# Optimization experiments

Hardware: AMD Instinct MI355X
Metric: run time of the kernel (lower is better)

The kernel has to match this reference:

```python
"""Hybrid decoder trunk: DEPTH layers, each with four parallel token-mixer head groups and a SwiGLU FFN.

Every sub-layer uses sandwich RMSNorm. One combined input projection feeds all mixers:
  A  chunked causal spatial-gating MLP (gMLP)
  B  Conformer convolution module (causal)
  C  native sparse attention with compressed, selected and sliding-window branches
  D  multi-scale causal pooling mixer
The four outputs are concatenated into one output projection.

Input:  x (BATCH, SEQ, D_MODEL) float32.
Output: (BATCH, SEQ, D_MODEL).
"""
import jax, jax.numpy as jnp
from jax import lax
import numpy as np

D_MODEL = 1024
BATCH = 16
SEQ = 2048
DEPTH = 4

N_MIXERS = 4
GW = D_MODEL // N_MIXERS
HEAD_DIM = 64
SG_HEADS = GW // HEAD_DIM
SG_CHUNK = 128
CONV_WIDTH = 31
NSA_HEADS = GW // HEAD_DIM
CMP_BLOCK = 32
CMP_STRIDE = 16
SLC_BLOCK = 64
SLC_TOPK = 8
WIN = 512
Q_BLOCK = 128
FORCE_BONUS = 1e4
NEG = -1e30
POOL_WINDOWS = (2, 4, 8, 16)
POOL_GROUP = GW // len(POOL_WINDOWS)
FFN_HIDDEN = -(-8 * D_MODEL // (3 * 256)) * 256
RMS_EPS = 1e-6
LN_EPS = 1e-5
IN_SIZES = (GW, GW, GW, GW, GW, 6 * HEAD_DIM, 3 * NSA_HEADS, GW)
IN_COLS = sum(IN_SIZES)


def rmsnorm(x, g):
    xf = x.astype(jnp.float32)
    r = lax.rsqrt(jnp.mean(xf * xf, axis=-1, keepdims=True) + RMS_EPS)
    return (xf * r).astype(x.dtype) * g


def layernorm(x, g, b):
    xf = x.astype(jnp.float32)
    mu = jnp.mean(xf, axis=-1, keepdims=True)
    var = jnp.mean(jnp.square(xf - mu), axis=-1, keepdims=True)
    return ((xf - mu) * lax.rsqrt(var + LN_EPS)).astype(x.dtype) * g + b


def spatial_gating(u, v, ln_g, w_s, b_s):
    B, S, _ = u.shape
    nc = S // SG_CHUNK
    v = layernorm(v, ln_g, jnp.zeros((), v.dtype))
    v = v.reshape(B, nc, SG_CHUNK, SG_HEADS, HEAD_DIM)
    w = jnp.tril(w_s)
    sv = jnp.einsum('hts,bcshd->bcthd', w, v) + b_s.T[None, None, :, :, None]
    return u * sv.reshape(B, S, GW)


def conformer_conv(a, gate, w_dw, b_dw, ln_g, ln_b, w_pw, b_pw):
    h = a * jax.nn.sigmoid(gate)
    h = lax.conv_general_dilated(
        h, w_dw[:, None, :], window_strides=(1,), padding=[(CONV_WIDTH - 1, 0)],
        dimension_numbers=('NWC', 'WIO', 'NWC'), feature_group_count=GW) + b_dw
    h = jax.nn.silu(layernorm(h, ln_g, ln_b))
    return h @ w_pw + b_pw


def nsa_mixer(q, kv, gate_logits, pos_k, pos_v, w1k, w2k, w1v, w2v):
    B, S, _ = q.shape
    H, D = NSA_HEADS, HEAD_DIM
    dt = q.dtype
    q = q.reshape(B, S, H, D) * (D ** -0.5)
    k_c, v_c, k_s, v_s, k_w, v_w = jnp.split(kv, 6, axis=-1)
    pos = np.arange(S)

    n_cmp = (S - CMP_BLOCK) // CMP_STRIDE + 1
    blk_idx = np.arange(n_cmp)[:, None] * CMP_STRIDE + np.arange(CMP_BLOCK)[None, :]

    def compress(t, pe, w1, w2):
        tb = (t[:, blk_idx] + pe).reshape(B, n_cmp, CMP_BLOCK * D)
        return jax.nn.silu(tb @ w1) @ w2

    kc = compress(k_c, pos_k, w1k, w2k)
    vc = compress(v_c, pos_v, w1v, w2v)
    cmp_end = np.arange(n_cmp) * CMP_STRIDE + CMP_BLOCK - 1
    cmask = cmp_end[None, :] <= pos[:, None]
    has_cmp = cmask.any(axis=-1)[:, None]
    s = jnp.einsum('bshd,bcd->bhsc', q, kc).astype(jnp.float32)
    p_cmp = jnp.where(has_cmp, jax.nn.softmax(jnp.where(cmask, s, NEG), axis=-1), 0.0)
    o_cmp = jnp.einsum('bhsc,bcd->bshd', p_cmp.astype(dt), vc)

    n_slc = S // SLC_BLOCK
    c_start = np.arange(n_cmp) * CMP_STRIDE
    j_start = np.arange(n_slc) * SLC_BLOCK
    overlap = ((c_start[:, None] <= j_start[None, :] + SLC_BLOCK - 1)
               & (c_start[:, None] + CMP_BLOCK - 1 >= j_start[None, :])).astype(np.float32)
    imp = jnp.einsum('bhsc,cj->bsj', p_cmp, overlap)
    cur = pos // SLC_BLOCK
    jj = np.arange(n_slc)[None, :]
    valid_blk = j_start[None, :] <= pos[:, None]
    forced = (jj == 0) | (jj == cur[:, None]) | (jj == cur[:, None] - 1)
    score = jnp.where(valid_blk, imp + jnp.where(forced, FORCE_BONUS, 0.0), NEG)
    k_sel = min(SLC_TOPK, n_slc)
    top_val, top_idx = lax.top_k(score, k_sel)
    sel_ok = top_val > NEG / 2

    nb = S // Q_BLOCK
    qb = q.reshape(B, nb, Q_BLOCK, H, D).transpose(1, 0, 2, 3, 4)
    ib = top_idx.reshape(B, nb, Q_BLOCK, k_sel).transpose(1, 0, 2, 3)
    okb = sel_ok.reshape(B, nb, Q_BLOCK, k_sel).transpose(1, 0, 2, 3)
    qposb = jnp.arange(S).reshape(nb, Q_BLOCK)

    def sel_block(args):
        qc, ic, okc, qp = args
        tok = ic[..., None] * SLC_BLOCK + jnp.arange(SLC_BLOCK)
        kg = jax.vmap(lambda t, i: t[i])(k_s, tok)
        vg = jax.vmap(lambda t, i: t[i])(v_s, tok)
        m = okc[..., None] & (tok <= qp[None, :, None, None])
        sc = jnp.einsum('bqhd,bqkld->bhqkl', qc, kg).astype(jnp.float32)
        sc = jnp.where(m[:, None], sc, NEG).reshape(B, H, Q_BLOCK, k_sel * SLC_BLOCK)
        pr = jax.nn.softmax(sc, axis=-1).reshape(B, H, Q_BLOCK, k_sel, SLC_BLOCK)
        return jnp.einsum('bhqkl,bqkld->bqhd', pr.astype(dt), vg)

    o_slc = lax.map(sel_block, (qb, ib, okb, qposb))
    o_slc = o_slc.transpose(1, 0, 2, 3, 4).reshape(B, S, H, D)

    kpad = jnp.pad(k_w, ((0, 0), (WIN, 0), (0, 0)))
    vpad = jnp.pad(v_w, ((0, 0), (WIN, 0), (0, 0)))
    band = np.arange(nb)[:, None] * Q_BLOCK + np.arange(WIN + Q_BLOCK)[None, :]
    kb = kpad[:, band]
    vb = vpad[:, band]
    rel = np.arange(WIN + Q_BLOCK)[None, :] - WIN - np.arange(Q_BLOCK)[:, None]
    wmask = ((rel <= 0) & (rel > -WIN))[None] & ((band - WIN) >= 0)[:, None, :]
    qw = q.reshape(B, nb, Q_BLOCK, H, D)
    sw = jnp.einsum('bnqhd,bnkd->bhnqk', qw, kb).astype(jnp.float32)
    pw = jax.nn.softmax(jnp.where(wmask, sw, NEG), axis=-1)
    o_win = jnp.einsum('bhnqk,bnkd->bnqhd', pw.astype(dt), vb).reshape(B, S, H, D)

    g = jax.nn.sigmoid(gate_logits.reshape(B, S, H, 3))
    o = g[..., 0:1] * o_cmp + g[..., 1:2] * o_slc + g[..., 2:3] * o_win
    return o.reshape(B, S, GW)


def pool_mixer(xd, w_pool, scale):
    B, S, _ = xd.shape
    xf = xd.astype(jnp.float32)
    cs = jnp.pad(jnp.cumsum(xf, axis=1), ((0, 0), (1, 0), (0, 0)))
    t1 = np.arange(1, S + 1)
    outs = []
    for gi, w in enumerate(POOL_WINDOWS):
        sl = slice(gi * POOL_GROUP, (gi + 1) * POOL_GROUP)
        lo = np.maximum(t1 - w, 0)
        cnt = np.minimum(t1, w).astype(np.float32)
        mean = (cs[:, 1:, sl] - cs[:, lo, sl]) / cnt[None, :, None]
        outs.append((mean - xf[..., sl]).astype(xd.dtype) @ w_pool[gi])
    return jnp.concatenate(outs, axis=-1) * scale


def hybrid_layer(x, g_pre_mix, g_post_mix, g_pre_ffn, g_post_ffn, w_in,
                 sg_ln_g, sg_w, sg_b, cv_w, cv_b, cv_ln_g, cv_ln_b, cv_pw, cv_pw_b,
                 cmp_pos_k, cmp_pos_v, cmp_w1_k, cmp_w2_k, cmp_w1_v, cmp_w2_v,
                 pool_w, pool_scale, w_out, ffn_w_gu, ffn_w_down):
    h = rmsnorm(x, g_pre_mix)
    z = h @ w_in
    offs = [int(o) for o in np.cumsum(IN_SIZES)[:-1]]
    a_u, a_v, b_a, b_g, c_q, c_kv, c_gate, d_in = jnp.split(z, offs, axis=-1)
    y_a = spatial_gating(a_u, a_v, sg_ln_g, sg_w, sg_b)
    y_b = conformer_conv(b_a, b_g, cv_w, cv_b, cv_ln_g, cv_ln_b, cv_pw, cv_pw_b)
    y_c = nsa_mixer(c_q, c_kv, c_gate, cmp_pos_k, cmp_pos_v, cmp_w1_k, cmp_w2_k, cmp_w1_v, cmp_w2_v)
    y_d = pool_mixer(d_in, pool_w, pool_scale)
    mix = jnp.concatenate([y_a, y_b, y_c, y_d], axis=-1) @ w_out
    x = x + rmsnorm(mix, g_post_mix)
    h = rmsnorm(x, g_pre_ffn)
    gate, up = jnp.split(h @ ffn_w_gu, 2, axis=-1)
    f = (jax.nn.silu(gate) * up) @ ffn_w_down
    return x + rmsnorm(f, g_post_ffn)


def setup_inputs(seed: int = 0) -> dict:
    key = jax.random.key(seed)
    ks = jax.random.split(key, 32)
    f32 = jnp.float32

    def nrm(k, shape, scale):
        return jax.random.normal(k, shape, f32) * scale

    def gain(k, shape):
        return 1.0 + nrm(k, shape, 0.05)

    L = DEPTH
    return {
        'x': nrm(ks[0], (BATCH, SEQ, D_MODEL), 1.0),
        'g_pre_mix': gain(ks[1], (L, D_MODEL)),
        'g_post_mix': gain(ks[2], (L, D_MODEL)),
        'g_pre_ffn': gain(ks[3], (L, D_MODEL)),
        'g_post_ffn': gain(ks[4], (L, D_MODEL)),
        'w_in': nrm(ks[5], (L, D_MODEL, IN_COLS), D_MODEL ** -0.5),
        'sg_ln_g': gain(ks[6], (L, GW)),
        'sg_w': nrm(ks[7], (L, SG_HEADS, SG_CHUNK, SG_CHUNK), SG_CHUNK ** -0.5),
        'sg_b': 1.0 + nrm(ks[8], (L, SG_HEADS, SG_CHUNK), 0.01),
        'cv_w': nrm(ks[9], (L, CONV_WIDTH, GW), CONV_WIDTH ** -0.5),
        'cv_b': nrm(ks[10], (L, GW), 0.01),
        'cv_ln_g': gain(ks[11], (L, GW)),
        'cv_ln_b': nrm(ks[12], (L, GW), 0.01),
        'cv_pw': nrm(ks[13], (L, GW, GW), GW ** -0.5),
        'cv_pw_b': nrm(ks[14], (L, GW), 0.01),
        'cmp_pos_k': nrm(ks[15], (L, CMP_BLOCK, HEAD_DIM), 0.1),
        'cmp_pos_v': nrm(ks[16], (L, CMP_BLOCK, HEAD_DIM), 0.1),
        'cmp_w1_k': nrm(ks[17], (L, CMP_BLOCK * HEAD_DIM, HEAD_DIM), (CMP_BLOCK * HEAD_DIM) ** -0.5),
        'cmp_w2_k': nrm(ks[18], (L, HEAD_DIM, HEAD_DIM), HEAD_DIM ** -0.5),
        'cmp_w1_v': nrm(ks[19], (L, CMP_BLOCK * HEAD_DIM, HEAD_DIM), (CMP_BLOCK * HEAD_DIM) ** -0.5),
        'cmp_w2_v': nrm(ks[20], (L, HEAD_DIM, HEAD_DIM), HEAD_DIM ** -0.5),
        'pool_w': nrm(ks[21], (L, len(POOL_WINDOWS), POOL_GROUP, POOL_GROUP), POOL_GROUP ** -0.5),
        'pool_scale': gain(ks[22], (L, GW)),
        'w_out': nrm(ks[23], (L, D_MODEL, D_MODEL), D_MODEL ** -0.5),
        'ffn_w_gu': nrm(ks[24], (L, D_MODEL, 2 * FFN_HIDDEN), D_MODEL ** -0.5),
        'ffn_w_down': nrm(ks[25], (L, FFN_HIDDEN, D_MODEL), FFN_HIDDEN ** -0.5),
    }


def reference(x, g_pre_mix, g_post_mix, g_pre_ffn, g_post_ffn, w_in,
              sg_ln_g, sg_w, sg_b, cv_w, cv_b, cv_ln_g, cv_ln_b, cv_pw, cv_pw_b,
              cmp_pos_k, cmp_pos_v, cmp_w1_k, cmp_w2_k, cmp_w1_v, cmp_w2_v,
              pool_w, pool_scale, w_out, ffn_w_gu, ffn_w_down):
    for l in range(DEPTH):
        x = hybrid_layer(x, g_pre_mix[l], g_post_mix[l], g_pre_ffn[l], g_post_ffn[l], w_in[l],
                         sg_ln_g[l], sg_w[l], sg_b[l], cv_w[l], cv_b[l], cv_ln_g[l], cv_ln_b[l],
                         cv_pw[l], cv_pw_b[l], cmp_pos_k[l], cmp_pos_v[l], cmp_w1_k[l], cmp_w2_k[l],
                         cmp_w1_v[l], cmp_w2_v[l], pool_w[l], pool_scale[l], w_out[l],
                         ffn_w_gu[l], ffn_w_down[l])
    return x
```

## Files before the change

### kernel.hip

```cpp
#include <hip/hip_runtime.h>
#include <hip/hip_cooperative_groups.h>
#include <cstdio>
#include <cstdint>
namespace cg = cooperative_groups;
namespace pg8 {
#define PG8_LAS __attribute__((address_space(3)))
typedef unsigned short bf16_t;
typedef short bf16x8 __attribute__((ext_vector_type(8)));
typedef float f32x4 __attribute__((ext_vector_type(4)));
typedef unsigned u32x4 __attribute__((ext_vector_type(4)));
constexpr int BM = 256, BK = 64, HALF = 128, HTB = HALF * BK * 2  , STAGE_BYTES = 8 * HTB, NXCD = 8, WGM = 8;

__host__ __device__ __forceinline__ int lds_byte(int r, int c) { const int st = (r >> 4) * 2 + (c >> 5), rr = r & 15, cc = c & 31, ob = rr * 64 + cc * 2; return st * 1024 + (ob ^ (((ob >> 9) & 1) << 5)); }
__host__ __device__ __forceinline__ void stage_rc(int b, int& R, int& C) { const int st = b / 1024, sb = b % 1024, swz = sb ^ (((sb >> 9) & 1) << 5); R = (st >> 1) * 16 + swz / 64; C = (st & 1) * 32 + (swz % 64) / 2; }
__host__ __device__ __forceinline__ int perm32(int rho) { const int n = rho >> 4, i = rho & 15; return 8 * (i >> 2) + 4 * n + (i & 3); }

struct Unit { int pm, pn; };
struct Gemm { const bf16_t* A; const bf16_t* Bt; int M, N, K; };

struct StaticOrder {
    int nM, nN, nwg, G, c;
    __host__ __device__ void init(int M, int N, int G_, int c_) { nM = M / BM; nN = N / BM; nwg = nM * nN; G = G_; c = c_; }
    __host__ __device__ bool next(int i, Unit& u) const {
        const long L = (long)i * G + c; if (L >= nwg) return false;
// ... 66 lines not shown
#pragma unroll
            for (int m = 0; m < 4; ++m) { bf16_t* rowp = O + (size_t)(row0 + ai * HALF + m * 16) * ldc + col0;
                const float r = rs[row0 + ai * HALF + m * 16];
                float h[8];
#pragma unroll
                for (int n = 0; n < 2; ++n)
#pragma unroll
                    for (int e = 0; e < 4; ++e) { const float g = acc[ai][0][m][n][e] * r, up = acc[ai][1][m][n][e] * r;
                        h[n * 4 + e] = g * __builtin_amdgcn_rcpf(1.0f + __builtin_amdgcn_exp2f(-1.4426950408889634f * g)) * up; }
                u32x4 w; w.x = cvt_pk_bf16(h[0], h[1]); w.y = cvt_pk_bf16(h[2], h[3]); w.z = cvt_pk_bf16(h[4], h[5]); w.w = cvt_pk_bf16(h[6], h[7]);
                *(u32x4*)rowp = w; }
    }
};
struct EpiBf16RS {
    static constexpr bool PERM = true, AFTER_DRAIN = false;
    bf16_t* O; int ldc; const float* rs;
    __device__ __forceinline__ void operator()(const f32x4 (&acc)[2][2][4][2], const Unit& u, int wr, int wc, int fr, int fq) const {
        const int row0 = u.pm * BM + wr * 64 + fr, col0 = u.pn * BM + wc * 32 + 8 * fq;
#pragma unroll
        for (int ai = 0; ai < 2; ++ai)
#pragma unroll
            for (int m = 0; m < 4; ++m) { bf16_t* rowp = O + (size_t)(row0 + ai * HALF + m * 16) * ldc + col0; const float r = rs[row0 + ai * HALF + m * 16];
#pragma unroll
                for (int bj = 0; bj < 2; ++bj) { const f32x4 v0 = acc[ai][bj][m][0] * r, v1 = acc[ai][bj][m][1] * r;
                    u32x4 w; w.x = cvt_pk_bf16(v0[0], v0[1]); w.y = cvt_pk_bf16(v0[2], v0[3]); w.z = cvt_pk_bf16(v1[0], v1[1]); w.w = cvt_pk_bf16(v1[2], v1[3]);
                    *(u32x4*)(rowp + bj * HALF) = w; } }
    }
};
template <class Epi, class Sched, bool ALIGN_EPI = false, bool SP2 = false>
__device__ __forceinline__ void gemm_phase(PG8_LAS unsigned char* lds, const Gemm g, const Sched& S, const Epi& E) {
    int tid_l = threadIdx.x; asm volatile("" : "+v"(tid_l));
    const int tid = tid_l, wid = __builtin_amdgcn_readfirstlane(tid >> 6), lane = tid & 63, wr = wid >> 2, wc = wid & 3, fr = lane & 15, fq = lane >> 4;
    const int K = g.K, nt = K / BK;
    unsigned voffA[2], voffB[2];
#pragma unroll
    for (int i = 0; i < 2; ++i) { int R, C; stage_rc(tid * 16 + i * 8192, R, C); const int Rb = Epi::PERM ? ((R & ~31) + perm32(R & 31)) : R;
        voffA[i] = (unsigned)(R * K + C) * 2u; voffB[i] = (unsigned)(Rb * K + C) * 2u; }
// ... 114 lines not shown
#endif
#ifndef PG8_ALIGN
#define PG8_ALIGN true
#endif

#define LAS __attribute__((address_space(3)))
typedef unsigned short bf16;
typedef unsigned v4u __attribute__((ext_vector_type(4)));
typedef unsigned v2u __attribute__((ext_vector_type(2)));
typedef float f32x4 __attribute__((ext_vector_type(4)));
typedef short bf16x8 __attribute__((ext_vector_type(8)));

constexpr int DM = 1024, NBATCH = 16, SEQ = 2048, DEPTH = 4, MROWS = NBATCH * SEQ, INC = 1932, ZC = 2048, FFH = 2816;
constexpr int NTHREADS = 512, NWAVES = 8;
constexpr int LDS_BYTES = 147456;
constexpr int ZC_AU = 0, ZC_AV = 256, ZC_BA = 512, ZC_BG = 768, ZC_Q = 1024, ZC_KC = 1280, ZC_VC = 1344, ZC_KS = 1408, ZC_VS = 1472, ZC_KW = 1536, ZC_VW = 1600, ZC_D = 1664, ZC_G = 1920;
constexpr size_t MiB = 1u << 20;
constexpr size_t WS_CTL = 0, CTL_BYTES = 16384;
constexpr size_t WS_W = 1 * MiB, WS_WL = 24 * MiB;
constexpr size_t WO_IN = 0, WO_OUT = 4 * MiB, WO_GU = 6 * MiB, WO_DN = 17 * MiB, WO_SG = 23 * MiB - 512 * 1024, WO_PW = WO_SG + 131072, WO_POOL = WO_PW + 131072, WO_W1K = WO_POOL + 32768, WO_W1V = WO_W1K + 262144;
static_assert(WO_DN + (size_t)1024 * 2816 * 2 <= WO_SG && WO_W1V + 262144 <= WS_WL, "weight map");
constexpr size_t WS_H = 98 * MiB, WS_Z = 162 * MiB, WS_MIX = 290 * MiB, WS_HID = 162 * MiB, WS_Y = 354 * MiB;
constexpr size_t WS_VTS = 482 * MiB, WS_VTW = 486 * MiB, WS_KC = 490 * MiB, WS_VCT = 490 * MiB + 262144, WS_R2 = 491 * MiB, WS_END = 493 * MiB;
static_assert(WS_HID + (size_t)MROWS * FFH * 2 <= WS_Y, "hid overlay");

#define LDS_WAIT() asm volatile("s_waitcnt lgkmcnt(0)" ::: "memory")
__device__ __forceinline__ float bflo(unsigned w) { return __uint_as_float(w << 16); }
__device__ __forceinline__ float bfhi(unsigned w) { return __uint_as_float(w & 0xffff0000u); }
__device__ __forceinline__ float bf2f(bf16 v) { return __uint_as_float((unsigned)v << 16); }
__device__ __forceinline__ unsigned f2bf(float f) { unsigned u = __float_as_uint(f); return (u + 0x7fffu + ((u >> 16) & 1u)) >> 16; }
__device__ __forceinline__ unsigned pk2(float lo, float hi) { unsigned r; asm("v_cvt_pk_bf16_f32 %0, %1, %2" : "=v"(r) : "v"(lo), "v"(hi)); return r; }
// ... 21 lines not shown
    LDS_WAIT();
    const int c = lane & 7;
#pragma unroll
    for (int j = 0; j < 4; ++j) { const int n = (lane >> 3) + 8 * j; const LAS float* s = scr + (8 * c) * 33 + n;
        v4u o; o.x = pk2(s[0 * 33], s[1 * 33]); o.y = pk2(s[2 * 33], s[3 * 33]); o.z = pk2(s[4 * 33], s[5 * 33]); o.w = pk2(s[6 * 33], s[7 * 33]);
        *(v4u*)(dst + (size_t)(n0d + n) * K + k0 + 8 * c) = o; }
    LDS_WAIT();
}
constexpr int TI_IN = 1024, TI_OUT = 512, TI_GU = 2816, TI_DN = 1408, TI_PW = 32, TI_POOL = 8, TI_W1 = 64;
constexpr int TI_LAYER = TI_IN + TI_OUT + TI_GU + TI_DN + TI_PW + TI_POOL + 2 * TI_W1;

__device__ __forceinline__ void prologue_item(ArgP A, int it, LAS float* scr, int lane) {
    const int l = it / TI_LAYER; int r = it % TI_LAYER;
    unsigned char* wl = A->ws + WS_W + (size_t)l * WS_WL;
    if (r < TI_IN) { const int kb = r >> 6, nb = r & 63, n0d = 32 * nb; int ns = n0d, nv = 32;
        if (n0d >= ZC_D && n0d < ZC_G) ns = n0d + 12; else if (n0d == ZC_G) { ns = 1664; nv = 12; } else if (n0d > ZC_G) { ns = 0; nv = 0; }
        tr_item(A->in[I_WIN] + (size_t)l * DM * INC, INC, DM, (bf16*)(wl + WO_IN), 64 * kb, n0d, ns, nv, scr, lane, A->in[I_GPM] + l * DM); return; }
    r -= TI_IN;
    if (r < TI_OUT) { const int kb = r >> 5, nb = r & 31;
        tr_item(A->in[I_WOUT] + (size_t)l * DM * DM, DM, DM, (bf16*)(wl + WO_OUT), 64 * kb, 32 * nb, 32 * nb, 32, scr, lane); return; }
    r -= TI_OUT;
    if (r < TI_GU) { const int kb = r / 176, nb = r % 176, n0d = 32 * nb, pn = n0d >> 8, bj = (n0d >> 7) & 1, i0 = n0d & 127;
        tr_item(A->in[I_GU] + (size_t)l * DM * 2 * FFH, 2 * FFH, DM, (bf16*)(wl + WO_GU), 64 * kb, n0d, bj * FFH + 128 * pn + i0, 32, scr, lane, A->in[I_GPF] + l * DM); return; }
    r -= TI_GU;
    if (r < TI_DN) { const int kb = r >> 5, nb = r & 31;
        tr_item(A->in[I_DN] + (size_t)l * FFH * DM, DM, FFH, (bf16*)(wl + WO_DN), 64 * kb, 32 * nb, 32 * nb, 32, scr, lane); return; }
    r -= TI_DN;
    if (r < TI_PW) { const int kb = r >> 3, nb = r & 7;
        tr_item(A->in[I_CVPW] + (size_t)l * 65536, 256, 256, (bf16*)(wl + WO_PW), 64 * kb, 32 * nb, 32 * nb, 32, scr, lane); return; }
    r -= TI_PW;
    if (r < TI_POOL) { const int g = r >> 1, nb = r & 1;
// ... 97 lines not shown
__device__ __forceinline__ void norm_bf(const bf16* XB, bf16* XO, const bf16* Yb, const float* g1, float* R2, float* out, int bid, int G, int wave, int lane) {
    f32x4 g[2][2];
#pragma unroll
    for (int j = 0; j < 2; ++j) { g[j][0] = *(const f32x4*)(g1 + 8 * lane + 512 * j); g[j][1] = *(const f32x4*)(g1 + 8 * lane + 512 * j + 4); }
    for (int c = bid; c < MROWS / 32; c += G) norm_bf_rows<LAST, 4>(XB, XO, Yb, g, R2, out, 32 * c + wave, 8, lane);
}

__device__ __forceinline__ void mixer_a(ArgP A, int l, int item, LAS unsigned char* lds, int tid, int wave, int lane) {
    const bf16* Z = (const bf16*)(A->ws + WS_Z); bf16* MIX = (bf16*)(A->ws + WS_MIX);
    const bf16* sgw = (const bf16*)(A->ws + WS_W + (size_t)l * WS_WL + WO_SG);
    const int b = item >> 4, ch = item & 15; const size_t r0 = (size_t)b * SEQ + 128 * ch;
    LAS bf16* VT = (LAS bf16*)lds;
    LAS float* ST = (LAS float*)(lds + 69632);
    { const int s = tid >> 2, qd = tid & 3; float sm = 0.f, sq = 0.f;
#pragma unroll
        for (int i = 0; i < 8; ++i) { const v4u w = *(const v4u*)(Z + (r0 + s) * ZC + ZC_AV + 64 * qd + 8 * i);
            const float a0 = bflo(w.x), a1 = bfhi(w.x), a2 = bflo(w.y), a3 = bfhi(w.y), a4 = bflo(w.z), a5 = bfhi(w.z), a6 = bflo(w.w), a7 = bfhi(w.w);
            sm += ((a0 + a1) + (a2 + a3)) + ((a4 + a5) + (a6 + a7)); sq += ((a0 * a0 + a1 * a1) + (a2 * a2 + a3 * a3)) + ((a4 * a4 + a5 * a5) + (a6 * a6 + a7 * a7)); }
        sm += __shfl_xor(sm, 1); sq += __shfl_xor(sq, 1); sm += __shfl_xor(sm, 2); sq += __shfl_xor(sq, 2);
        const float mu = sm * (1.0f / 256.0f), var = fmaxf(sq * (1.0f / 256.0f) - mu * mu, 0.f);
        if (qd == 0) { ST[2 * s] = mu; ST[2 * s + 1] = 1.0f / sqrtf(var + 1e-5f); } }
    __syncthreads();
    { const int s = tid & 127, og = tid >> 7; const float mu = ST[2 * s], rs = ST[2 * s + 1];
        const float* gp = A->in[I_SGLN] + l * 256;
#pragma unroll 2
        for (int i = 0; i < 8; ++i) { const int oct = og + 4 * i;
            const v4u w = *(const v4u*)(Z + (r0 + s) * ZC + ZC_AV + 8 * oct);
            const f32x4 g0 = *(const f32x4*)(gp + 8 * oct), g1 = *(const f32x4*)(gp + 8 * oct + 4);
            LAS bf16* vp = VT + (8 * oct) * 136 + s;
            vp[0 * 136] = (bf16)f2bf((bflo(w.x) - mu) * rs * g0.x); vp[1 * 136] = (bf16)f2bf((bfhi(w.x) - mu) * rs * g0.y);
            vp[2 * 136] = (bf16)f2bf((bflo(w.y) - mu) * rs * g0.z); vp[3 * 136] = (bf16)f2bf((bfhi(w.y) - mu) * rs * g0.w);
            vp[4 * 136] = (bf16)f2bf((bflo(w.z) - mu) * rs * g1.x); vp[5 * 136] = (bf16)f2bf((bfhi(w.z) - mu) * rs * g1.y);
            vp[6 * 136] = (bf16)f2bf((bflo(w.w) - mu) * rs * g1.z); vp[7 * 136] = (bf16)f2bf((bfhi(w.w) - mu) * rs * g1.w); } }
    __syncthreads();
    const int h = wave >> 1, th = wave & 1, fr = lane & 15, q = lane >> 4;
    f32x4 acc[4][4];
#pragma unroll
    for (int a = 0; a < 4; ++a)
#pragma unroll
        for (int c = 0; c < 4; ++c) acc[a][c] = (f32x4){0.f, 0.f, 0.f, 0.f};
    const bf16* Wb = sgw + (size_t)h * 128 * 128;
#pragma unroll 2
    for (int ks = 0; ks < 4; ++ks) {
        v4u vf[4];
#pragma unroll
        for (int nt = 0; nt < 4; ++nt) vf[nt] = *(const LAS v4u*)(VT + (64 * h + 16 * nt + fr) * 136 + 32 * ks + 8 * q);
#pragma unroll
        for (int mt = 0; mt < 4; ++mt) { const int t = 64 * th + 16 * mt + fr; const v4u wf = *(const v4u*)(Wb + t * 128 + 32 * ks + 8 * q);
#pragma unroll
            for (int nt = 0; nt < 4; ++nt) acc[mt][nt] = mfma16(vf[nt], wf, acc[mt][nt]); }
    }
#pragma unroll
    for (int mt = 0; mt < 4; ++mt) { const int t = 64 * th + 16 * mt + fr; const float bias = A->in[I_SGB][l * 512 + h * 128 + t];
#pragma unroll
        for (int nt = 0; nt < 4; ++nt) { const int d0 = 64 * h + 16 * nt + 4 * q;
            const v2u uw = *(const v2u*)(Z + (r0 + t) * ZC + ZC_AU + d0); const f32x4 a = acc[mt][nt];
            v2u o; o.x = pk2(bflo(uw.x) * (a.x + bias), bfhi(uw.x) * (a.y + bias)); o.y = pk2(bflo(uw.y) * (a.z + bias), bfhi(uw.y) * (a.w + bias));
            *(v2u*)(MIX + (r0 + t) * DM + d0) = o; } }
    __syncthreads();
}

__device__ __forceinline__ void mixer_b(ArgP A, int l, int item, LAS unsigned char* lds, int tid, int wave, int lane) {
    const bf16* Z = (const bf16*)(A->ws + WS_Z); bf16* MIX = (bf16*)(A->ws + WS_MIX);
    const bf16* pwt = (const bf16*)(A->ws + WS_W + (size_t)l * WS_WL + WO_PW);
    const int b = item >> 5, tau = item & 31, t0 = 64 * tau; const size_t r0 = (size_t)b * SEQ + t0;
    LAS bf16* Ht = (LAS bf16*)lds;
    LAS float* CO = (LAS float*)(lds + 49152);
    LAS bf16* AT = (LAS bf16*)lds;
#pragma unroll
    for (int it_ = 0; it_ < 6; ++it_) { const int idx = tid + it_ * NTHREADS; if (idx >= 94 * 32) break; const int i = idx >> 5, oct = idx & 31, t = t0 - 30 + i; v4u o = (v4u){0u, 0u, 0u, 0u};
        if (t >= 0) { const bf16* zp = Z + ((size_t)b * SEQ + t) * ZC; const v4u a = *(const v4u*)(zp + ZC_BA + 8 * oct), g = *(const v4u*)(zp + ZC_BG + 8 * oct);
            o.x = pk2(bflo(a.x) * sigmoidf_(bflo(g.x)), bfhi(a.x) * sigmoidf_(bfhi(g.x))); o.y = pk2(bflo(a.y) * sigmoidf_(bflo(g.y)), bfhi(a.y) * sigmoidf_(bfhi(g.y)));
            o.z = pk2(bflo(a.z) * sigmoidf_(bflo(g.z)), bfhi(a.z) * sigmoidf_(bfhi(g.z))); o.w = pk2(bflo(a.w) * sigmoidf_(bflo(g.w)), bfhi(a.w) * sigmoidf_(bfhi(g.w))); }
        *(LAS v4u*)(Ht + i * 256 + 8 * oct) = o; }
    __syncthreads();
    { const int c = tid & 255, half = tid >> 8; float wt[31];
#pragma unroll
        for (int w = 0; w < 31; ++w) wt[w] = A->in[I_CVW][(size_t)l * 31 * 256 + w * 256 + c];
        const float bias = A->in[I_CVB][l * 256 + c];
#pragma unroll 1
        for (int tg = 0; tg < 4; ++tg) { const int tb = 32 * half + 8 * tg; float ac[8];
#pragma unroll
            for (int j = 0; j < 8; ++j) ac[j] = bias;
#pragma unroll
            for (int i = 0; i < 38; ++i) { const float hv = bf2f(Ht[(tb + i) * 256 + c]);
#pragma unroll
                for (int j = 0; j < 8; ++j) if (i - j >= 0 && i - j < 31) ac[j] += hv * wt[i - j]; }
#pragma unroll
            for (int j = 0; j < 8; ++j) CO[(tb + j) * 256 + c] = ac[j]; } }
// ... 61 lines not shown
#pragma unroll
    for (int j = 0; j < 32; ++j) { const int jj = 32 * half + j, t = t0 + jj;
        if (j > 0) s += xv[15 + j] - xv[15 + j - W];
        const int cnt = (t + 1 < W) ? (t + 1) : W;
        AT[jj * 264 + c] = (bf16)f2bf(s / (float)cnt - xv[15 + j]); }
}

__device__ __forceinline__ void mixer_d(ArgP A, int l, int item, LAS unsigned char* lds, int tid, int wave, int lane) {
    const bf16* Z = (const bf16*)(A->ws + WS_Z); bf16* MIX = (bf16*)(A->ws + WS_MIX);
    const bf16* poolt = (const bf16*)(A->ws + WS_W + (size_t)l * WS_WL + WO_POOL);
    bf16* VTS = (bf16*)(A->ws + WS_VTS); bf16* VTW = (bf16*)(A->ws + WS_VTW);
    const int b = item >> 5, tau = item & 31, t0 = 64 * tau; const size_t r0 = (size_t)b * SEQ + t0;
    LAS bf16* Xt = (LAS bf16*)lds;
    LAS bf16* AT = (LAS bf16*)(lds + 40960);
    LAS bf16* TS = (LAS bf16*)(lds + 75776);
#pragma unroll
    for (int it_ = 0; it_ < 5; ++it_) { const int idx = tid + it_ * NTHREADS; if (idx >= 79 * 32) break; const int i = idx >> 5, oct = idx & 31, t = t0 - 15 + i; v4u o = (v4u){0u, 0u, 0u, 0u};
        if (t >= 0) o = *(const v4u*)(Z + ((size_t)b * SEQ + t) * ZC + ZC_D + 8 * oct);
        *(LAS v4u*)(Xt + i * 256 + 8 * oct) = o; }
    { const int tok = tid & 63, oct = tid >> 6; const bf16* zp = Z + (r0 + tok) * ZC;
        const v4u a = *(const v4u*)(zp + ZC_VS + 8 * oct), c = *(const v4u*)(zp + ZC_VW + 8 * oct);
        LAS bf16* p0 = TS + (8 * oct) * 72 + tok; LAS bf16* p1 = p0 + 4608;
        p0[0] = (bf16)(a.x & 0xffffu); p0[72] = (bf16)(a.x >> 16); p0[144] = (bf16)(a.y & 0xffffu); p0[216] = (bf16)(a.y >> 16);
        p0[288] = (bf16)(a.z & 0xffffu); p0[360] = (bf16)(a.z >> 16); p0[432] = (bf16)(a.w & 0xffffu); p0[504] = (bf16)(a.w >> 16);
        p1[0] = (bf16)(c.x & 0xffffu); p1[72] = (bf16)(c.x >> 16); p1[144] = (bf16)(c.y & 0xffffu); p1[216] = (bf16)(c.y >> 16);
        p1[288] = (bf16)(c.z & 0xffffu); p1[360] = (bf16)(c.z >> 16); p1[432] = (bf16)(c.w & 0xffffu); p1[504] = (bf16)(c.w >> 16); }
    __syncthreads();
#if MIXD_NEW
    { const int c = tid & 255, half = tid >> 8, g = c >> 6;
        if (g == 0) pool_means<2>(Xt, AT, c, half, t0); else if (g == 1) pool_means<4>(Xt, AT, c, half, t0); else if (g == 2) pool_means<8>(Xt, AT, c, half, t0); else pool_means<16>(Xt, AT, c, half, t0); }
#else
    { const int c = tid & 255, half = tid >> 8, g = c >> 6, w = 2 << g;
        for (int j = 0; j < 32; ++j) { const int jj = 32 * half + j, t = t0 + jj; float s = 0.f;
            for (int i = 0; i < w; ++i) s += bf2f(Xt[(15 + jj - i) * 256 + c]);
            const int cnt = (t + 1 < w) ? (t + 1) : w;
            const float mval = s / (float)cnt - bf2f(Xt[(15 + jj) * 256 + c]);
// ... 30 lines not shown
    bf16* KC = (bf16*)(A->ws + WS_KC); bf16* VCT = (bf16*)(A->ws + WS_VCT);
    const int b = item >> 4, kv = (item >> 3) & 1, mt = item & 7;
    const int colb = kv ? ZC_VC : ZC_KC;
    const float* pos = A->in[kv ? I_POSV : I_POSK] + l * 2048;
    const bf16* w1t = (const bf16*)(A->ws + WS_W + (size_t)l * WS_WL + (kv ? WO_W1V : WO_W1K));
    const float* w2 = A->in[kv ? I_W2V : I_W2K] + l * 4096;
    LAS float* RED = (LAS float*)lds;
    LAS float* H1 = (LAS float*)(lds + 32768);
    const int fr = lane & 15, q = lane >> 4, c = 16 * mt + fr; const bool cok = c < 127;
    f32x4 acc[4];
#pragma unroll
    for (int n = 0; n < 4; ++n) acc[n] = (f32x4){0.f, 0.f, 0.f, 0.f};
#pragma unroll 4
    for (int kk = 0; kk < 8; ++kk) { const int ks = 8 * wave + kk, ltok = ks >> 1, dd = 32 * (ks & 1) + 8 * q;
        v4u af = (v4u){0u, 0u, 0u, 0u};
        if (cok) { const v4u zw = *(const v4u*)(Z + ((size_t)b * SEQ + 16 * c + ltok) * ZC + colb + dd);
            const f32x4 p0 = *(const f32x4*)(pos + ltok * 64 + dd), p1 = *(const f32x4*)(pos + ltok * 64 + dd + 4);
            af.x = pk2(bflo(zw.x) + p0.x, bfhi(zw.x) + p0.y); af.y = pk2(bflo(zw.y) + p0.z, bfhi(zw.y) + p0.w);
            af.z = pk2(bflo(zw.z) + p1.x, bfhi(zw.z) + p1.y); af.w = pk2(bflo(zw.w) + p1.z, bfhi(zw.w) + p1.w); }
#pragma unroll
        for (int nt = 0; nt < 4; ++nt) { const v4u bfr = *(const v4u*)(w1t + (16 * nt + fr) * 2048 + 32 * ks + 8 * q); acc[nt] = mfma16(af, bfr, acc[nt]); } }
#pragma unroll
    for (int nt = 0; nt < 4; ++nt)
#pragma unroll
        for (int rg = 0; rg < 4; ++rg) RED[(wave * 16 + 4 * q + rg) * 64 + 16 * nt + fr] = acc[nt][rg];
    __syncthreads();
#pragma unroll
    for (int x = 0; x < 2; ++x) { const int o = tid + 512 * x, cc = o >> 6, n = o & 63; float s = 0.f;
#pragma unroll
        for (int w = 0; w < 8; ++w) s += RED[(w * 16 + cc) * 64 + n];
        H1[o] = siluf_(s); }
// ... 109 lines not shown
#define MIX ((bf16*)(A->ws + WS_MIX))
#define VTS ((const bf16*)(A->ws + WS_VTS))
#define VTW ((const bf16*)(A->ws + WS_VTW))
#define KC ((const bf16*)(A->ws + WS_KC))
#define VCT ((const bf16*)(A->ws + WS_VCT))
    const int jq = item >> 8, ib = item & 255, b = 2 * (ib & 7) + ((ib >> 3) & 1), a = ib >> 4;
    const int tau = jq ? 31 - a : a;
    const int t0 = 64 * tau, curb = tau, wlo = (tau >= 8) ? tau - 8 : 0;
    LAS bf16* KT = (LAS bf16*)lds; LAS bf16* VT = KT + 9216;
    LAS bf16* TB = (LAS bf16*)(lds + 35840);
    LAS float* PS = (LAS float*)(lds + 72704) + wave * (16 * 132);
    LAS float* IMP = (LAS float*)(lds + 140288) + wave * 128;
    LAS unsigned* WANY = (LAS unsigned*)(lds + 144384);
    const int fr = lane & 15, q = lane >> 4, tt = fr >> 2, hh = fr & 3;
    const int skey = tid >> 3, spc = tid & 7;
    const bf16* kbase = Z + ((size_t)b * SEQ + skey) * ZC + 8 * spc;
    const size_t vbase = ((size_t)b * 64 + skey) * SEQ + 8 * spc;
    v4u kr = *(const v4u*)(kbase + ZC_KS), vr = *(const v4u*)(VTS + vbase);
    int tq[2]; size_t grow[2]; v4u qf[2][2]; float g0[2], g1[2], g2[2];
#pragma unroll
    for (int g = 0; g < 2; ++g) { tq[g] = t0 + 8 * wave + 4 * g + tt; grow[g] = (size_t)b * SEQ + tq[g];
#pragma unroll
        for (int ks = 0; ks < 2; ++ks) { const v4u w = *(const v4u*)(Z + grow[g] * ZC + ZC_Q + 64 * hh + 32 * ks + 8 * q);
            const float qs = 0.125f * 1.4426950408889634f;
            qf[g][ks].x = pk2(bflo(w.x) * qs, bfhi(w.x) * qs); qf[g][ks].y = pk2(bflo(w.y) * qs, bfhi(w.y) * qs);
            qf[g][ks].z = pk2(bflo(w.z) * qs, bfhi(w.z) * qs); qf[g][ks].w = pk2(bflo(w.w) * qs, bfhi(w.w) * qs); }
        g0[g] = sigmoidf_(bf2f(Z[grow[g] * ZC + ZC_G + 3 * hh + 0])); g1[g] = sigmoidf_(bf2f(Z[grow[g] * ZC + ZC_G + 3 * hh + 1])); g2[g] = sigmoidf_(bf2f(Z[grow[g] * ZC + ZC_G + 3 * hh + 2])); }
#pragma unroll
    for (int x = 0; x < 2; ++x) { const int pi = tid + 512 * x;
        { const int c = pi >> 3, pc = pi & 7; *(LAS v4u*)(KT + c * 72 + 8 * pc) = *(const v4u*)(KC + ((size_t)b * 128 + c) * 64 + 8 * pc); }
        { const int c = pi >> 3, pc = pi & 7; const v4u w = *(const v4u*)(VCT + ((size_t)b * 128 + c) * 64 + 8 * pc); LAS bf16* vp = VT + (8 * pc) * 136 + c;
            vp[0] = (bf16)(w.x & 0xffffu); vp[136] = (bf16)(w.x >> 16); vp[272] = (bf16)(w.y & 0xffffu); vp[408] = (bf16)(w.y >> 16);
            vp[544] = (bf16)(w.z & 0xffffu); vp[680] = (bf16)(w.z >> 16); vp[816] = (bf16)(w.w & 0xffffu); vp[952] = (bf16)(w.w >> 16); } }
    __syncthreads();
    f32x4 facc[2][4];
    unsigned msk[2], wny[2];
#pragma unroll 1
    for (int g = 0; g < 2; ++g) {
        const int t = t0 + 8 * wave + 4 * g + tt;
        const v4u q0 = g ? qf[1][0] : qf[0][0], q1 = g ? qf[1][1] : qf[0][1];
        f32x4 s[8];
#pragma unroll
// ... 55 lines not shown
    if (lane == 0) WANY[wave] = wny[0] | wny[1];
    *(LAS v4u*)(TB + skey * 72 + 8 * spc) = kr; *(LAS v4u*)(TB + 4608 + skey * 72 + 8 * spc) = vr;
    __syncthreads();
    unsigned uni = 0;
#pragma unroll
    for (int w = 0; w < 8; ++w) uni |= WANY[w];
    int cph = 0, cj = 0, nph = 0, nj = 0, tb = 0;
#define ATT_ADV(ph, j) do { if (ph == 0) { const unsigned rem = uni & ~((2u << j) - 1u); if (rem) j = __builtin_ctz(rem); else { ph = 1; j = wlo; } } else if (++j > curb) ph = 2; } while (0)
    ATT_ADV(nph, nj);
    float m_run[2] = {-1e4f, -1e4f}; f32x4 o5[2], o[2][4];
#pragma unroll
    for (int g = 0; g < 2; ++g) { o5[g] = (f32x4){0.f, 0.f, 0.f, 0.f};
#pragma unroll
        for (int dt = 0; dt < 4; ++dt) o[g][dt] = (f32x4){0.f, 0.f, 0.f, 0.f}; }
    while (cph != 2) {
        if (nph != 2) { kr = *(const v4u*)(kbase + (size_t)(64 * nj) * ZC + (nph ? ZC_KW : ZC_KS)); vr = *(const v4u*)((nph ? VTW : VTS) + vbase + 64 * nj); }
        { const LAS bf16* Kb = TB + tb * 9216; const LAS bf16* Vb = Kb + 4608; const int kb = 64 * cj;
            const bool need[2] = { cph ? true : (bool)((wny[0] >> cj) & 1u), cph ? true : (bool)((wny[1] >> cj) & 1u) };
            if (need[0] || need[1]) { const float rb[2] = { (cph || ((msk[0] >> cj) & 1u)) ? 0.f : -1e30f, (cph || ((msk[1] >> cj) & 1u)) ? 0.f : -1e30f };
                const int tA = tq[0], tB = tq[1], wl = cph ? 512 : (1 << 30);
                attn_tile2(Kb, Vb, qf, fr, q, m_run, o5, o, need, rb, (cj == curb) || (cph && cj <= wlo),
                           [=](int g, int kk) { const int kp = kb + kk, tg = g ? tB : tA; return (kp <= tg) && (kp > tg - wl); }); } }
        if (nph != 2) { LAS bf16* Kn = TB + (tb ^ 1) * 9216; *(LAS v4u*)(Kn + skey * 72 + 8 * spc) = kr; *(LAS v4u*)(Kn + 4608 + skey * 72 + 8 * spc) = vr; }
        if (cph == 0 && nph == 1) {
#pragma unroll
            for (int g = 0; g < 2; ++g) { const float lt = __shfl(o5[g][0], fr); const float sc = g1[g] / lt;
#pragma unroll
                for (int dt = 0; dt < 4; ++dt) { facc[g][dt] = facc[g][dt] + o[g][dt] * sc; o[g][dt] = (f32x4){0.f, 0.f, 0.f, 0.f}; }
                m_run[g] = -1e4f; o5[g] = (f32x4){0.f, 0.f, 0.f, 0.f}; } }
        __syncthreads();
        cph = nph; cj = nj; tb ^= 1; ATT_ADV(nph, nj);
    }
#undef ATT_ADV
#pragma unroll
    for (int g = 0; g < 2; ++g) { const float lt = __shfl(o5[g][0], fr); const float sc = g2[g] / lt;
#pragma unroll
        for (int dt = 0; dt < 4; ++dt) { const f32x4 v = facc[g][dt] + o[g][dt] * sc; v2u w; w.x = pk2(v.x, v.y); w.y = pk2(v.z, v.w);
            *(v2u*)(MIX + grow[g] * DM + 512 + 64 * hh + 16 * dt + 4 * q) = w; } }
}
#undef Z
#undef MIX
#undef VTS
#undef VTW
#undef KC
#undef VCT

#define XB_TMO      128
#define XB_XCNT(j)  (256  + 64 * (j))
#define XB_XSUB(j)  (1280 + 64 * (j))
#define XB_XGEN(j)  (2304 + 64 * (j))
#define XB_TOP      3328
#define XB_TOPGEN   3392
#define XCD_BAR_WORDS 3456
#define XB_SPIN_CAP (1u << 18)
// ... 108 lines not shown
        if (ph == 0) {
#if PHSEL & 1
            LAS float* scr = (LAS float*)(lds + wave * 16384);
            for (int it = gw; it < DEPTH * TI_LAYER; it += ngw) prologue_item(A, it, scr, lane);
            for (int idx = bid * NTHREADS + tid; idx < DEPTH * 65536; idx += G * NTHREADS) { const int l = idx >> 16, rem = idx & 65535, tq = (rem >> 7) & 127, sq = rem & 127;
                ((bf16*)(ws + WS_W + (size_t)l * WS_WL + WO_SG))[rem] = (sq <= tq) ? (bf16)f2bf(A->in[I_SGW][idx]) : (bf16)0; }
            norm_first(A->in[I_X], H, R2, bid, G, wave, lane);
#endif
            continue;
        }
        const int l = (ph - 1) >> 3, st = (ph - 1) & 7;
        unsigned char* wl = ws + WS_W + (size_t)l * WS_WL;
        if (st == 0) {
#if PHSEL & 2
            pg8::Gemm g{H, (const bf16*)(wl + WO_IN), MROWS, ZC, DM}; pg8::StaticOrder S; S.init(MROWS, ZC, G, bid);
            pg8::EpiBf16RS E{Zb, ZC, R2 + (size_t)(2 * l) * MROWS};
            pg8::gemm_phase<pg8::EpiBf16RS, pg8::StaticOrder, PG8_ALIGN, PG8_SP2>(lds, g, S, E);
#endif
        } else if (st == 1) {
#if PHSEL & 4
            for (int it0 = bid; it0 < 1536 + (ITREP ? 512 : 0); it0 += G) {
                int it = it0; int tid_i = tid; ArgP A_i = A; asm volatile("" : "+v"(tid_i), "+s"(A_i));
                const int lane_i = tid_i & 63, wave_i = __builtin_amdgcn_readfirstlane(tid_i >> 6);
                if (it0 >= 1536) { const int e = it0 - 1536; if (ITREP == 1) { if (e >= 256) continue; it = e; } else if (ITREP == 2) it = 256 + e; else if (ITREP == 4) it = 768 + e; else { if (e >= 256) continue; it = 1280 + e; } }
                if (it < 256) {
#if PHSEL & 256
                    mixer_a(A_i, l, it, lds, tid_i, wave_i, lane_i);
#endif
                } else if (it < 768) {
#if PHSEL & 512
                    mixer_b(A_i, l, it - 256, lds, tid_i, wave_i, lane_i);
// ... 79 lines not shown
```

Baseline: 4.436 ms.

## Store input-projection output as column-tiled planes and batch mixer loads

The input-projection GEMM epilogue now writes Z as eight contiguous 256-column planes instead of one row-major 2048-wide matrix. Every mixer reads Z through a new plane-aware address macro, and the NSA gate and pooling column blocks are reordered to match. Each mixer then reads a contiguous 512-byte row slice per token, which should improve locality and DRAM page behaviour. The conv and pooling loaders also issue all global loads into registers before doing the compute and LDS stores, exposing more memory-level parallelism at the cost of extra registers.

```diff
diff --git a/kernel.hip b/kernel.hip
--- a/kernel.hip
+++ b/kernel.hip
@@ -104,13 +104,13 @@
 };
 struct EpiBf16RS {
     static constexpr bool PERM = true, AFTER_DRAIN = false;
-    bf16_t* O; int ldc; const float* rs;
+    bf16_t* O; int ldc; const float* rs; size_t ts;
     __device__ __forceinline__ void operator()(const f32x4 (&acc)[2][2][4][2], const Unit& u, int wr, int wc, int fr, int fq) const {
-        const int row0 = u.pm * BM + wr * 64 + fr, col0 = u.pn * BM + wc * 32 + 8 * fq;
+        const int row0 = u.pm * BM + wr * 64 + fr, col0 = wc * 32 + 8 * fq;
 #pragma unroll
         for (int ai = 0; ai < 2; ++ai)
 #pragma unroll
-            for (int m = 0; m < 4; ++m) { bf16_t* rowp = O + (size_t)(row0 + ai * HALF + m * 16) * ldc + col0; const float r = rs[row0 + ai * HALF + m * 16];
+            for (int m = 0; m < 4; ++m) { bf16_t* rowp = O + (size_t)u.pn * ts + (size_t)(row0 + ai * HALF + m * 16) * ldc + col0; const float r = rs[row0 + ai * HALF + m * 16];
 #pragma unroll
                 for (int bj = 0; bj < 2; ++bj) { const f32x4 v0 = acc[ai][bj][m][0] * r, v1 = acc[ai][bj][m][1] * r;
                     u32x4 w; w.x = cvt_pk_bf16(v0[0], v0[1]); w.y = cvt_pk_bf16(v0[2], v0[3]); w.z = cvt_pk_bf16(v1[0], v1[1]); w.w = cvt_pk_bf16(v1[2], v1[3]);
@@ -255,7 +255,9 @@
 constexpr int DM = 1024, NBATCH = 16, SEQ = 2048, DEPTH = 4, MROWS = NBATCH * SEQ, INC = 1932, ZC = 2048, FFH = 2816;
 constexpr int NTHREADS = 512, NWAVES = 8;
 constexpr int LDS_BYTES = 147456;
-constexpr int ZC_AU = 0, ZC_AV = 256, ZC_BA = 512, ZC_BG = 768, ZC_Q = 1024, ZC_KC = 1280, ZC_VC = 1344, ZC_KS = 1408, ZC_VS = 1472, ZC_KW = 1536, ZC_VW = 1600, ZC_D = 1664, ZC_G = 1920;
+constexpr int ZC_AU = 0, ZC_AV = 256, ZC_BA = 512, ZC_BG = 768, ZC_Q = 1024, ZC_KC = 1280, ZC_VC = 1344, ZC_KS = 1408, ZC_VS = 1472, ZC_KW = 1536, ZC_VW = 1600, ZC_G = 1664, ZC_D = 1792;
+constexpr size_t ZT = (size_t)NBATCH * SEQ * 256;
+#define ZP(Zb, row, col) ((Zb) + (size_t)((col) >> 8) * ZT + (size_t)(row) * 256 + ((col) & 255))
 constexpr size_t MiB = 1u << 20;
 constexpr size_t WS_CTL = 0, CTL_BYTES = 16384;
 constexpr size_t WS_W = 1 * MiB, WS_WL = 24 * MiB;
@@ -307,7 +309,7 @@
     const int l = it / TI_LAYER; int r = it % TI_LAYER;
     unsigned char* wl = A->ws + WS_W + (size_t)l * WS_WL;
     if (r < TI_IN) { const int kb = r >> 6, nb = r & 63, n0d = 32 * nb; int ns = n0d, nv = 32;
-        if (n0d >= ZC_D && n0d < ZC_G) ns = n0d + 12; else if (n0d == ZC_G) { ns = 1664; nv = 12; } else if (n0d > ZC_G) { ns = 0; nv = 0; }
+        if (n0d >= ZC_D) ns = 1676 + (n0d - ZC_D); else if (n0d == ZC_G) { ns = 1664; nv = 12; } else if (n0d > ZC_G) { ns = 0; nv = 0; }
         tr_item(A->in[I_WIN] + (size_t)l * DM * INC, INC, DM, (bf16*)(wl + WO_IN), 64 * kb, n0d, ns, nv, scr, lane, A->in[I_GPM] + l * DM); return; }
     r -= TI_IN;
     if (r < TI_OUT) { const int kb = r >> 5, nb = r & 31;
@@ -435,7 +437,7 @@
     LAS float* ST = (LAS float*)(lds + 69632);
     { const int s = tid >> 2, qd = tid & 3; float sm = 0.f, sq = 0.f;
 #pragma unroll
-        for (int i = 0; i < 8; ++i) { const v4u w = *(const v4u*)(Z + (r0 + s) * ZC + ZC_AV + 64 * qd + 8 * i);
+        for (int i = 0; i < 8; ++i) { const v4u w = *(const v4u*)ZP(Z, r0 + s, ZC_AV + 64 * qd + 8 * i);
             const float a0 = bflo(w.x), a1 = bfhi(w.x), a2 = bflo(w.y), a3 = bfhi(w.y), a4 = bflo(w.z), a5 = bfhi(w.z), a6 = bflo(w.w), a7 = bfhi(w.w);
             sm += ((a0 + a1) + (a2 + a3)) + ((a4 + a5) + (a6 + a7)); sq += ((a0 * a0 + a1 * a1) + (a2 * a2 + a3 * a3)) + ((a4 * a4 + a5 * a5) + (a6 * a6 + a7 * a7)); }
         sm += __shfl_xor(sm, 1); sq += __shfl_xor(sq, 1); sm += __shfl_xor(sm, 2); sq += __shfl_xor(sq, 2);
@@ -446,7 +448,7 @@
         const float* gp = A->in[I_SGLN] + l * 256;
 #pragma unroll 2
         for (int i = 0; i < 8; ++i) { const int oct = og + 4 * i;
-            const v4u w = *(const v4u*)(Z + (r0 + s) * ZC + ZC_AV + 8 * oct);
+            const v4u w = *(const v4u*)ZP(Z, r0 + s, ZC_AV + 8 * oct);
             const f32x4 g0 = *(const f32x4*)(gp + 8 * oct), g1 = *(const f32x4*)(gp + 8 * oct + 4);
             LAS bf16* vp = VT + (8 * oct) * 136 + s;
             vp[0 * 136] = (bf16)f2bf((bflo(w.x) - mu) * rs * g0.x); vp[1 * 136] = (bf16)f2bf((bfhi(w.x) - mu) * rs * g0.y);
@@ -475,7 +477,7 @@
     for (int mt = 0; mt < 4; ++mt) { const int t = 64 * th + 16 * mt + fr; const float bias = A->in[I_SGB][l * 512 + h * 128 + t];
 #pragma unroll
         for (int nt = 0; nt < 4; ++nt) { const int d0 = 64 * h + 16 * nt + 4 * q;
-            const v2u uw = *(const v2u*)(Z + (r0 + t) * ZC + ZC_AU + d0); const f32x4 a = acc[mt][nt];
+            const v2u uw = *(const v2u*)ZP(Z, r0 + t, ZC_AU + d0); const f32x4 a = acc[mt][nt];
             v2u o; o.x = pk2(bflo(uw.x) * (a.x + bias), bfhi(uw.x) * (a.y + bias)); o.y = pk2(bflo(uw.y) * (a.z + bias), bfhi(uw.y) * (a.w + bias));
             *(v2u*)(MIX + (r0 + t) * DM + d0) = o; } }
     __syncthreads();
@@ -488,12 +490,18 @@
     LAS bf16* Ht = (LAS bf16*)lds;
     LAS float* CO = (LAS float*)(lds + 49152);
     LAS bf16* AT = (LAS bf16*)lds;
-#pragma unroll
-    for (int it_ = 0; it_ < 6; ++it_) { const int idx = tid + it_ * NTHREADS; if (idx >= 94 * 32) break; const int i = idx >> 5, oct = idx & 31, t = t0 - 30 + i; v4u o = (v4u){0u, 0u, 0u, 0u};
-        if (t >= 0) { const bf16* zp = Z + ((size_t)b * SEQ + t) * ZC; const v4u a = *(const v4u*)(zp + ZC_BA + 8 * oct), g = *(const v4u*)(zp + ZC_BG + 8 * oct);
-            o.x = pk2(bflo(a.x) * sigmoidf_(bflo(g.x)), bfhi(a.x) * sigmoidf_(bfhi(g.x))); o.y = pk2(bflo(a.y) * sigmoidf_(bflo(g.y)), bfhi(a.y) * sigmoidf_(bfhi(g.y)));
-            o.z = pk2(bflo(a.z) * sigmoidf_(bflo(g.z)), bfhi(a.z) * sigmoidf_(bfhi(g.z))); o.w = pk2(bflo(a.w) * sigmoidf_(bflo(g.w)), bfhi(a.w) * sigmoidf_(bfhi(g.w))); }
-        *(LAS v4u*)(Ht + i * 256 + 8 * oct) = o; }
+    {
+        v4u av[6], gv[6];
+#pragma unroll
+        for (int it_ = 0; it_ < 6; ++it_) { int idx = tid + it_ * NTHREADS; idx = idx < 94 * 32 ? idx : 94 * 32 - 1; const int i = idx >> 5, oct = idx & 31, t = t0 - 30 + i;
+            const size_t zr = (size_t)b * SEQ + (t > 0 ? t : 0); av[it_] = *(const v4u*)ZP(Z, zr, ZC_BA + 8 * oct); gv[it_] = *(const v4u*)ZP(Z, zr, ZC_BG + 8 * oct); }
+#pragma unroll
+        for (int it_ = 0; it_ < 6; ++it_) { const int idx = tid + it_ * NTHREADS; if (idx < 94 * 32) { const int i = idx >> 5, oct = idx & 31, t = t0 - 30 + i; v4u o = (v4u){0u, 0u, 0u, 0u};
+                if (t >= 0) { const v4u a = av[it_], g = gv[it_];
+                    o.x = pk2(bflo(a.x) * sigmoidf_(bflo(g.x)), bfhi(a.x) * sigmoidf_(bfhi(g.x))); o.y = pk2(bflo(a.y) * sigmoidf_(bflo(g.y)), bfhi(a.y) * sigmoidf_(bfhi(g.y)));
+                    o.z = pk2(bflo(a.z) * sigmoidf_(bflo(g.z)), bfhi(a.z) * sigmoidf_(bfhi(g.z))); o.w = pk2(bflo(a.w) * sigmoidf_(bflo(g.w)), bfhi(a.w) * sigmoidf_(bfhi(g.w))); }
+                *(LAS v4u*)(Ht + i * 256 + 8 * oct) = o; } }
+    }
     __syncthreads();
     { const int c = tid & 255, half = tid >> 8; float wt[31];
 #pragma unroll
@@ -585,12 +593,17 @@
     LAS bf16* Xt = (LAS bf16*)lds;
     LAS bf16* AT = (LAS bf16*)(lds + 40960);
     LAS bf16* TS = (LAS bf16*)(lds + 75776);
-#pragma unroll
-    for (int it_ = 0; it_ < 5; ++it_) { const int idx = tid + it_ * NTHREADS; if (idx >= 79 * 32) break; const int i = idx >> 5, oct = idx & 31, t = t0 - 15 + i; v4u o = (v4u){0u, 0u, 0u, 0u};
-        if (t >= 0) o = *(const v4u*)(Z + ((size_t)b * SEQ + t) * ZC + ZC_D + 8 * oct);
-        *(LAS v4u*)(Xt + i * 256 + 8 * oct) = o; }
-    { const int tok = tid & 63, oct = tid >> 6; const bf16* zp = Z + (r0 + tok) * ZC;
-        const v4u a = *(const v4u*)(zp + ZC_VS + 8 * oct), c = *(const v4u*)(zp + ZC_VW + 8 * oct);
+    {
+        v4u xv[5];
+#pragma unroll
+        for (int it_ = 0; it_ < 5; ++it_) { int idx = tid + it_ * NTHREADS; idx = idx < 79 * 32 ? idx : 79 * 32 - 1; const int i = idx >> 5, oct = idx & 31, t = t0 - 15 + i;
+            xv[it_] = *(const v4u*)ZP(Z, (size_t)b * SEQ + (t > 0 ? t : 0), ZC_D + 8 * oct); }
+#pragma unroll
+        for (int it_ = 0; it_ < 5; ++it_) { const int idx = tid + it_ * NTHREADS; if (idx < 79 * 32) { const int i = idx >> 5, oct = idx & 31, t = t0 - 15 + i;
+                *(LAS v4u*)(Xt + i * 256 + 8 * oct) = (t >= 0) ? xv[it_] : (v4u){0u, 0u, 0u, 0u}; } }
+    }
+    { const int tok = tid & 63, oct = tid >> 6;
+        const v4u a = *(const v4u*)ZP(Z, r0 + tok, ZC_VS + 8 * oct), c = *(const v4u*)ZP(Z, r0 + tok, ZC_VW + 8 * oct);
         LAS bf16* p0 = TS + (8 * oct) * 72 + tok; LAS bf16* p1 = p0 + 4608;
         p0[0] = (bf16)(a.x & 0xffffu); p0[72] = (bf16)(a.x >> 16); p0[144] = (bf16)(a.y & 0xffffu); p0[216] = (bf16)(a.y >> 16);
         p0[288] = (bf16)(a.z & 0xffffu); p0[360] = (bf16)(a.z >> 16); p0[432] = (bf16)(a.w & 0xffffu); p0[504] = (bf16)(a.w >> 16);
@@ -651,7 +664,7 @@
 #pragma unroll 4
     for (int kk = 0; kk < 8; ++kk) { const int ks = 8 * wave + kk, ltok = ks >> 1, dd = 32 * (ks & 1) + 8 * q;
         v4u af = (v4u){0u, 0u, 0u, 0u};
-        if (cok) { const v4u zw = *(const v4u*)(Z + ((size_t)b * SEQ + 16 * c + ltok) * ZC + colb + dd);
+        if (cok) { const v4u zw = *(const v4u*)ZP(Z, (size_t)b * SEQ + 16 * c + ltok, colb + dd);
             const f32x4 p0 = *(const f32x4*)(pos + ltok * 64 + dd), p1 = *(const f32x4*)(pos + ltok * 64 + dd + 4);
             af.x = pk2(bflo(zw.x) + p0.x, bfhi(zw.x) + p0.y); af.y = pk2(bflo(zw.y) + p0.z, bfhi(zw.y) + p0.w);
             af.z = pk2(bflo(zw.z) + p1.x, bfhi(zw.z) + p1.y); af.w = pk2(bflo(zw.w) + p1.z, bfhi(zw.w) + p1.w); }
@@ -791,18 +804,19 @@
     LAS unsigned* WANY = (LAS unsigned*)(lds + 144384);
     const int fr = lane & 15, q = lane >> 4, tt = fr >> 2, hh = fr & 3;
     const int skey = tid >> 3, spc = tid & 7;
-    const bf16* kbase = Z + ((size_t)b * SEQ + skey) * ZC + 8 * spc;
+    const size_t krow = (size_t)b * SEQ + skey;
+#define KADDR(j, col) ZP(Z, krow + 64 * (j), (col) + 8 * spc)
     const size_t vbase = ((size_t)b * 64 + skey) * SEQ + 8 * spc;
-    v4u kr = *(const v4u*)(kbase + ZC_KS), vr = *(const v4u*)(VTS + vbase);
+    v4u kr = *(const v4u*)KADDR(0, ZC_KS), vr = *(const v4u*)(VTS + vbase);
     int tq[2]; size_t grow[2]; v4u qf[2][2]; float g0[2], g1[2], g2[2];
 #pragma unroll
     for (int g = 0; g < 2; ++g) { tq[g] = t0 + 8 * wave + 4 * g + tt; grow[g] = (size_t)b * SEQ + tq[g];
 #pragma unroll
-        for (int ks = 0; ks < 2; ++ks) { const v4u w = *(const v4u*)(Z + grow[g] * ZC + ZC_Q + 64 * hh + 32 * ks + 8 * q);
+        for (int ks = 0; ks < 2; ++ks) { const v4u w = *(const v4u*)ZP(Z, grow[g], ZC_Q + 64 * hh + 32 * ks + 8 * q);
             const float qs = 0.125f * 1.4426950408889634f;
             qf[g][ks].x = pk2(bflo(w.x) * qs, bfhi(w.x) * qs); qf[g][ks].y = pk2(bflo(w.y) * qs, bfhi(w.y) * qs);
             qf[g][ks].z = pk2(bflo(w.z) * qs, bfhi(w.z) * qs); qf[g][ks].w = pk2(bflo(w.w) * qs, bfhi(w.w) * qs); }
-        g0[g] = sigmoidf_(bf2f(Z[grow[g] * ZC + ZC_G + 3 * hh + 0])); g1[g] = sigmoidf_(bf2f(Z[grow[g] * ZC + ZC_G + 3 * hh + 1])); g2[g] = sigmoidf_(bf2f(Z[grow[g] * ZC + ZC_G + 3 * hh + 2])); }
+        g0[g] = sigmoidf_(bf2f(*ZP(Z, grow[g], ZC_G + 3 * hh + 0))); g1[g] = sigmoidf_(bf2f(*ZP(Z, grow[g], ZC_G + 3 * hh + 1))); g2[g] = sigmoidf_(bf2f(*ZP(Z, grow[g], ZC_G + 3 * hh + 2))); }
 #pragma unroll
     for (int x = 0; x < 2; ++x) { const int pi = tid + 512 * x;
         { const int c = pi >> 3, pc = pi & 7; *(LAS v4u*)(KT + c * 72 + 8 * pc) = *(const v4u*)(KC + ((size_t)b * 128 + c) * 64 + 8 * pc); }
@@ -888,7 +902,7 @@
 #pragma unroll
         for (int dt = 0; dt < 4; ++dt) o[g][dt] = (f32x4){0.f, 0.f, 0.f, 0.f}; }
     while (cph != 2) {
-        if (nph != 2) { kr = *(const v4u*)(kbase + (size_t)(64 * nj) * ZC + (nph ? ZC_KW : ZC_KS)); vr = *(const v4u*)((nph ? VTW : VTS) + vbase + 64 * nj); }
+        if (nph != 2) { kr = *(const v4u*)KADDR(nj, nph ? ZC_KW : ZC_KS); vr = *(const v4u*)((nph ? VTW : VTS) + vbase + 64 * nj); }
         { const LAS bf16* Kb = TB + tb * 9216; const LAS bf16* Vb = Kb + 4608; const int kb = 64 * cj;
             const bool need[2] = { cph ? true : (bool)((wny[0] >> cj) & 1u), cph ? true : (bool)((wny[1] >> cj) & 1u) };
             if (need[0] || need[1]) { const float rb[2] = { (cph || ((msk[0] >> cj) & 1u)) ? 0.f : -1e30f, (cph || ((msk[1] >> cj) & 1u)) ? 0.f : -1e30f };
@@ -912,6 +926,7 @@
         for (int dt = 0; dt < 4; ++dt) { const f32x4 v = facc[g][dt] + o[g][dt] * sc; v2u w; w.x = pk2(v.x, v.y); w.y = pk2(v.z, v.w);
             *(v2u*)(MIX + grow[g] * DM + 512 + 64 * hh + 16 * dt + 4 * q) = w; } }
 }
+#undef KADDR
 #undef Z
 #undef MIX
 #undef VTS
@@ -1050,7 +1065,7 @@
         if (st == 0) {
 #if PHSEL & 2
             pg8::Gemm g{H, (const bf16*)(wl + WO_IN), MROWS, ZC, DM}; pg8::StaticOrder S; S.init(MROWS, ZC, G, bid);
-            pg8::EpiBf16RS E{Zb, ZC, R2 + (size_t)(2 * l) * MROWS};
+            pg8::EpiBf16RS E{Zb, 256, R2 + (size_t)(2 * l) * MROWS, ZT};
             pg8::gemm_phase<pg8::EpiBf16RS, pg8::StaticOrder, PG8_ALIGN, PG8_SP2>(lds, g, S, E);
 #endif
         } else if (st == 1) {
```

Result: no change. 4.430 ms (-0.1%).
